# Optimization experiments

Hardware: AMD Instinct MI355X
Metric: run time of the kernel (lower is better)

The kernel has to match this reference:

```python
"""Hybrid bidirectional encoder block (1 layer) with parallel gated token mixers and a PEER channel mixer.

Per layer l:
  h    = RMSNorm(x)
  proj = h @ W_in            single combined projection, columns partitioned into
                             [HGRN2 q | HGRN2 i | HGRN2 f_fwd | HGRN2 f_bwd | HGRN2 out-gate |
                              conv B | conv C | conv h | memory-attn q | 3 merge gates]
  A: bidirectional HGRN2 (4 heads, state 128x128, chunkwise), group RMSNorm, swish output gate
  B: short gated conv  y = B * conv3(C * h), centred depthwise width-3
  M: 4-head cross-attention into 256 memory tokens (mem)
  each branch projected to D_MODEL, merged with per-channel sigmoid gates, one output projection
  x    = x + W_out(sum_n sigmoid(g_n) * W_n(branch_n))
  x    = x + PEER(RMSNorm(x))   8 heads, product keys 128x128 -> 16384 single-neuron experts
  y    = RMSNorm_final(x)
Inputs: x (BATCH, SEQ, D_MODEL), mem (BATCH, 256, D_MODEL), per-layer weights.
Output: (BATCH, SEQ, D_MODEL).
"""
import jax, jax.numpy as jnp
from jax import lax

D_MODEL = 1024
BATCH = 16
SEQ = 2048
DEPTH = 1

EPS = 1e-6
N_MEM = 256
BRANCH_WIDTH = 512
N_BRANCH = 3
HG_HEADS = 4
HG_DK = 128
HG_DV = 128
HG_WIDTH = HG_HEADS * HG_DV
HG_CHUNK = 64
SC_WIDTH = BRANCH_WIDTH
SC_KERNEL = 3
MX_HEADS = 4
MX_HD = 128
MX_WIDTH = MX_HEADS * MX_HD
IN_SPLITS = tuple(BRANCH_WIDTH * i for i in range(1, 10))
IN_COLS = 9 * BRANCH_WIDTH + N_BRANCH * D_MODEL
PEER_HEADS = 8
PEER_NKEYS = 128
PEER_N = PEER_NKEYS * PEER_NKEYS
PEER_DQ = 256
PEER_TOPK = 16
PEER_TOKEN_BLOCK = 128


def rms_norm(x, g):
    xf = x.astype(jnp.float32)
    y = xf * lax.rsqrt(jnp.mean(xf * xf, axis=-1, keepdims=True) + EPS)
    return (y * g.astype(jnp.float32)).astype(x.dtype)


def hgrn2_chunk_scan(q, k, v, log_f):
    """Forward-direction HGRN2 recurrence in chunkwise form (float32).
    S_t = diag(f_t) S_{t-1} + k_t v_t^T,  o_t = S_t^T q_t.
    q, k, log_f: (B, S, H, DK); v: (B, S, H, DV) -> (B, S, H, DV)."""
    B, S, H, _ = q.shape
    C = HG_CHUNK
    n = S // C
    to_chunks = lambda t: t.reshape(B, n, C, H, t.shape[-1]).transpose(0, 3, 1, 2, 4)
    q, k, v, log_f = map(to_chunks, (q, k, v, log_f))
    G = jnp.cumsum(log_f, axis=3)
    G_ref = G[:, :, :, C // 2 - 1:C // 2, :]
    q_r = q * jnp.exp(G - G_ref)
    k_r = k * jnp.exp(G_ref - G)
    scores = jnp.einsum('bhncd,bhnsd->bhncs', q_r, k_r)
    mask = jnp.tril(jnp.ones((C, C), dtype=bool))
    intra = jnp.einsum('bhncs,bhnse->bhnce', jnp.where(mask, scores, 0.0), v)
    G_last = G[:, :, :, -1:, :]
    dS = jnp.einsum('bhncd,bhnce->bhnde', k * jnp.exp(G_last - G), v)
    decay = jnp.exp(G_last[:, :, :, 0, :])

    def step(S_prev, inp):
        dS_c, dec_c = inp
        return dec_c[..., None] * S_prev + dS_c, S_prev

    S0 = jnp.zeros((B, H, q.shape[-1], v.shape[-1]), jnp.float32)
    _, S_start = lax.scan(step, S0, (jnp.moveaxis(dS, 2, 0), jnp.moveaxis(decay, 2, 0)))
    S_start = jnp.moveaxis(S_start, 0, 2)
    inter = jnp.einsum('bhncd,bhnde->bhnce', q * jnp.exp(G), S_start)
    o = intra + inter
    return o.transpose(0, 2, 3, 1, 4).reshape(B, S, H, v.shape[-1])


def hgrn2_direction(q, v, z, lb, reverse):
    """One scan direction with its own forget-gate logits z and lower bound lb."""
    B, S = z.shape[:2]
    zf = z.astype(jnp.float32)
    log_f = jnp.log(lb + (1.0 - lb) * jax.nn.sigmoid(zf))
    k = (1.0 - lb) * jax.nn.sigmoid(-zf)
    heads = lambda t: t.reshape(B, S, HG_HEADS, HG_DK)
    args = (heads(q), heads(k), v.reshape(B, S, HG_HEADS, HG_DV), heads(log_f))
    if reverse:
        args = tuple(jnp.flip(t, axis=1) for t in args)
    o = hgrn2_chunk_scan(*args)
    return jnp.flip(o, axis=1) if reverse else o


def token_mixers(h, mem, w_in, lb, hg_norm_g, sc_conv_w, mem_norm_g, w_mem_kv, w_branch, w_out):
    B, S, _ = h.shape
    proj = h @ w_in
    hq, hi, hf_fwd, hf_bwd, hg, sb, sc, sh, mq, gates = jnp.split(proj, IN_SPLITS, axis=-1)

    q = jax.nn.silu(hq.astype(jnp.float32))
    v = hi.astype(jnp.float32)
    o = hgrn2_direction(q, v, hf_fwd, lb[0], False) + hgrn2_direction(q, v, hf_bwd, lb[1], True)
    o = o * lax.rsqrt(jnp.mean(o * o, axis=-1, keepdims=True) + EPS)
    y_hg = (o.reshape(B, S, HG_WIDTH) * hg_norm_g.astype(jnp.float32)
            * jax.nn.silu(hg.astype(jnp.float32))).astype(h.dtype)

    u = sc * sh
    conv = lax.conv_general_dilated(u, sc_conv_w[:, None, :], window_strides=(1,), padding='SAME',
                                    dimension_numbers=('NWC', 'WIO', 'NWC'),
                                    feature_group_count=SC_WIDTH)
    y_sc = sb * conv

    m = rms_norm(mem, mem_norm_g)
    mk, mv = jnp.split(m @ w_mem_kv, 2, axis=-1)
    qh = mq.reshape(B, S, MX_HEADS, MX_HD)
    kh = mk.reshape(B, N_MEM, MX_HEADS, MX_HD)
    vh = mv.reshape(B, N_MEM, MX_HEADS, MX_HD)
    logits = jnp.einsum('bshd,bmhd->bhsm', qh, kh).astype(jnp.float32) * (MX_HD ** -0.5)
    p = jax.nn.softmax(logits, axis=-1).astype(h.dtype)
    y_mx = jnp.einsum('bhsm,bmhd->bshd', p, vh).reshape(B, S, MX_WIDTH)

    branches = jnp.stack([y_hg, y_sc, y_mx], axis=2)
    projected = jnp.einsum('bsnc,ncd->bsnd', branches, w_branch)
    gate = jax.nn.sigmoid(gates.reshape(B, S, N_BRANCH, D_MODEL))
    merged = jnp.sum(gate * projected, axis=2)
    return merged @ w_out


def peer(h, w_q, sub_keys, u, v):
    """Product-key retrieval over PEER_N single-neuron experts."""
    B, S, D = h.shape
    T = B * S
    hf = h.reshape(T, D)
    q = (hf @ w_q).reshape(T, PEER_HEADS, 2, PEER_DQ // 2).astype(jnp.float32)
    s = jnp.einsum('thpd,hpkd->thpk', q, sub_keys.astype(jnp.float32))
    top_s, top_i = lax.top_k(s, PEER_TOPK)
    cand_s = (top_s[:, :, 0, :, None] + top_s[:, :, 1, None, :]).reshape(T, PEER_HEADS, -1)
    cand_i = (top_i[:, :, 0, :, None] * PEER_NKEYS + top_i[:, :, 1, None, :]).reshape(T, PEER_HEADS, -1)
    best_s, best_pos = lax.top_k(cand_s, PEER_TOPK)
    expert_idx = jnp.take_along_axis(cand_i, best_pos, axis=-1)
    gate = jax.nn.softmax(best_s, axis=-1).astype(h.dtype)

    nb = T // PEER_TOKEN_BLOCK

    def block(args):
        xb, idxb, gb = args
        ub = jnp.take(u, idxb, axis=0)
        act = jax.nn.gelu(jnp.einsum('td,thkd->thk', xb, ub), approximate=False)
        vb = jnp.take(v, idxb, axis=0)
        return jnp.einsum('thk,thkd->td', gb * act, vb)

    out = lax.map(block, (hf.reshape(nb, PEER_TOKEN_BLOCK, D),
                          expert_idx.reshape(nb, PEER_TOKEN_BLOCK, PEER_HEADS, PEER_TOPK),
                          gate.reshape(nb, PEER_TOKEN_BLOCK, PEER_HEADS, PEER_TOPK)))
    return out.reshape(B, S, D)


def setup_inputs(seed: int = 0) -> dict:
    key = jax.random.key(seed)
    ks = jax.random.split(key, 20)
    f32 = jnp.float32
    nrm = lambda k, shape, scale: jax.random.normal(k, shape, f32) * scale
    gain = lambda k, shape: 1.0 + 0.05 * jax.random.normal(k, shape, f32)
    return {
        "x": nrm(ks[0], (BATCH, SEQ, D_MODEL), 1.0),
        "mem": nrm(ks[1], (BATCH, N_MEM, D_MODEL), 1.0),
        "norm_mix_g": gain(ks[2], (DEPTH, D_MODEL)),
        "w_in": nrm(ks[3], (DEPTH, D_MODEL, IN_COLS), D_MODEL ** -0.5),
        "hg_lb": nrm(ks[4], (DEPTH + 1, 2, HG_WIDTH), 0.1),
        "hg_norm_g": gain(ks[5], (DEPTH, HG_WIDTH)),
        "sc_conv_w": nrm(ks[6], (DEPTH, SC_KERNEL, SC_WIDTH), SC_KERNEL ** -0.5),
        "mem_norm_g": gain(ks[7], (DEPTH, D_MODEL)),
        "w_mem_kv": nrm(ks[8], (DEPTH, D_MODEL, 2 * MX_WIDTH), D_MODEL ** -0.5),
        "w_branch": nrm(ks[9], (DEPTH, N_BRANCH, BRANCH_WIDTH, D_MODEL), BRANCH_WIDTH ** -0.5),
        "w_out": nrm(ks[10], (DEPTH, D_MODEL, D_MODEL), D_MODEL ** -0.5),
        "norm_ffn_g": gain(ks[11], (DEPTH, D_MODEL)),
        "peer_w_q": nrm(ks[12], (DEPTH, D_MODEL, PEER_HEADS * PEER_DQ), D_MODEL ** -0.5),
        "peer_sub_keys": nrm(ks[13], (DEPTH, PEER_HEADS, 2, PEER_NKEYS, PEER_DQ // 2), (PEER_DQ // 2) ** -0.5),
        "peer_u": nrm(ks[14], (DEPTH, PEER_N, D_MODEL), D_MODEL ** -0.5),
        "peer_v": nrm(ks[15], (DEPTH, PEER_N, D_MODEL), D_MODEL ** -0.5),
        "final_norm_g": gain(ks[16], (D_MODEL,)),
    }


def reference(x, mem, norm_mix_g, w_in, hg_lb, hg_norm_g, sc_conv_w, mem_norm_g, w_mem_kv,
              w_branch, w_out, norm_ffn_g, peer_w_q, peer_sub_keys, peer_u, peer_v, final_norm_g):
    lb_table = jnp.cumsum(jax.nn.softmax(hg_lb.astype(jnp.float32), axis=0), axis=0)
    for l in range(DEPTH):
        h = rms_norm(x, norm_mix_g[l])
        x = x + token_mixers(h, mem, w_in[l], lb_table[l], hg_norm_g[l], sc_conv_w[l],
                             mem_norm_g[l], w_mem_kv[l], w_branch[l], w_out[l])
        h = rms_norm(x, norm_ffn_g[l])
        x = x + peer(h, peer_w_q[l], peer_sub_keys[l], peer_u[l], peer_v[l])
    return rms_norm(x, final_norm_g)
```

## Files before the change

kernel.hip:

```cpp
#include <hip/hip_runtime.h>
#include <cstdio>
#include <cstdint>

#ifndef MK_N_LAUNCHES
#define MK_N_LAUNCHES 1
#endif

#define LAS __attribute__((address_space(3)))
#define GAS __attribute__((address_space(1)))
typedef unsigned short bf16;
typedef short bf16x8 __attribute__((ext_vector_type(8)));
typedef short s16x4 __attribute__((ext_vector_type(4)));
typedef short v4i16_t __attribute__((ext_vector_type(4)));
typedef float f32x2 __attribute__((ext_vector_type(2)));
typedef float f32x4 __attribute__((ext_vector_type(4)));
typedef float f32x16 __attribute__((ext_vector_type(16)));
typedef unsigned u32x2 __attribute__((ext_vector_type(2)));
typedef unsigned u32x4 __attribute__((ext_vector_type(4)));
typedef __bf16 bf16x2_t __attribute__((ext_vector_type(2)));
typedef GAS unsigned gu32;
#define RLX_AGENT __ATOMIC_RELAXED, __HIP_MEMORY_SCOPE_AGENT
#define DI __device__ __forceinline__

constexpr int D_MODEL = 1024, BATCH = 16, SEQ = 2048, T_ALL = BATCH * SEQ;
// ... 745 lines not shown
        float y[8];
#pragma unroll
        for (int k = 0; k < 4; ++k) {
            const float w0l = k < 2 ? wa0[2 * k] : wa1[2 * k - 4], w0h = k < 2 ? wa0[2 * k + 1] : wa1[2 * k - 3];
            const float w1l = k < 2 ? wb0[2 * k] : wb1[2 * k - 4], w1h = k < 2 ? wb0[2 * k + 1] : wb1[2 * k - 3];
            const float w2l = k < 2 ? wc0[2 * k] : wc1[2 * k - 4], w2h = k < 2 ? wc0[2 * k + 1] : wc1[2 * k - 3];
            y[2 * k]     = bflo(sb[k]) * (w0l * (bflo(c0[k]) * bflo(h0[k])) + w1l * (bflo(c1[k]) * bflo(h1[k])) + w2l * (bflo(c2[k]) * bflo(h2[k])));
            y[2 * k + 1] = bfhi(sb[k]) * (w0h * (bfhi(c0[k]) * bfhi(h0[k])) + w1h * (bfhi(c1[k]) * bfhi(h1[k])) + w2h * (bfhi(c2[k]) * bfhi(h2[k]))); }
        u32x4 o; o.x = cvtpk(y[0], y[1]); o.y = cvtpk(y[2], y[3]); o.z = cvtpk(y[4], y[5]); o.w = cvtpk(y[6], y[7]);
        *(u32x4*)(ysc + (size_t)t * 512 + c8 * 8) = o;
    }
}

DI unsigned ord_key(float v, int idx) { unsigned u = __builtin_bit_cast(unsigned, v); u ^= (u >> 31) ? 0xFFFFFFFFu : 0x80000000u; return (u & 0xFFFFFF80u) | (unsigned)(127 - idx); }
DI float key_val(unsigned k) { unsigned u = k & 0xFFFFFF80u; u = (u & 0x80000000u) ? (u ^ 0x80000000u) : ~u; return __builtin_bit_cast(float, u); }
DI float dot2bf(unsigned a, unsigned b, float c) { return __builtin_amdgcn_fdot2_f32_bf16(__builtin_bit_cast(bf16x2_t, a), __builtin_bit_cast(bf16x2_t, b), c, false); }
DI float dot8(const u32x4& a, const u32x4& b, float c) { c = dot2bf(a.x, b.x, c); c = dot2bf(a.y, b.y, c); c = dot2bf(a.z, b.z, c); return dot2bf(a.w, b.w, c); }
__host__ __device__ constexpr int cand_off(int i) { return i == 0 ? 0 : i == 1 ? 16 : i == 2 ? 24 : i == 3 ? 29 : i == 4 ? 33 : i == 5 ? 36 : i == 6 ? 38 : i == 7 ? 40 : 34 + i; }
__host__ __device__ constexpr int cand_i(int c) { return c < 16 ? 0 : c < 24 ? 1 : c < 29 ? 2 : c < 33 ? 3 : c < 36 ? 4 : c < 38 ? 5 : c < 40 ? 6 : c < 42 ? 7 : c - 34; }
__host__ __device__ constexpr int cand_pos(int c) { return cand_i(c) * 16 + (c - cand_off(cand_i(c))); }

#define PEER_CE(i, j) do { const unsigned hi_ = max(k[i], k[j]), lo_ = min(k[i], k[j]); k[i] = hi_; k[j] = lo_; } while (0)
DI void peer_topk_first(const float* srow, LAS float* ssc, LAS int* six, int lane) {
    const int gq = lane >> 4, li = lane & 15;
    const float* sl = srow + (gq >> 1) * 256 + (gq & 1) * 128 + li * 8;
    f32x4 nva = *(const f32x4*)sl, nvb = *(const f32x4*)(sl + 4);
#pragma unroll 1
    for (int hp = 0; hp < 4; ++hp) {
        const f32x4 va = nva, vb = nvb;
        if (hp < 3) { nva = *(const f32x4*)(sl + 512 * (hp + 1)); nvb = *(const f32x4*)(sl + 512 * (hp + 1) + 4); }
        unsigned k[8];
        k[0] = ord_key(va.x, li * 8 + 0); k[1] = ord_key(va.y, li * 8 + 1); k[2] = ord_key(va.z, li * 8 + 2); k[3] = ord_key(va.w, li * 8 + 3);
        k[4] = ord_key(vb.x, li * 8 + 4); k[5] = ord_key(vb.y, li * 8 + 5); k[6] = ord_key(vb.z, li * 8 + 6); k[7] = ord_key(vb.w, li * 8 + 7);
        PEER_CE(0, 1); PEER_CE(2, 3); PEER_CE(4, 5); PEER_CE(6, 7); PEER_CE(0, 2); PEER_CE(1, 3); PEER_CE(4, 6); PEER_CE(5, 7); PEER_CE(1, 2); PEER_CE(5, 6);
        PEER_CE(0, 4); PEER_CE(1, 5); PEER_CE(2, 6); PEER_CE(3, 7); PEER_CE(2, 4); PEER_CE(3, 5); PEER_CE(1, 2); PEER_CE(3, 4); PEER_CE(5, 6);
        unsigned mine = 0u;
#pragma unroll
        for (int rd = 0; rd < 16; ++rd) {
            const unsigned m = row_max16(k[0]);
            mine = (li == rd) ? m : mine;
            const bool wn = (k[0] == m);
            k[0] = wn ? k[1] : k[0]; k[1] = wn ? k[2] : k[1]; k[2] = wn ? k[3] : k[2]; k[3] = wn ? k[4] : k[3];
            k[4] = wn ? k[5] : k[4]; k[5] = wn ? k[6] : k[5]; k[6] = wn ? k[7] : k[6]; k[7] = wn ? 0u : k[7];
        }
        const int o = ((2 * hp + (gq >> 1)) * 2 + (gq & 1)) * 16 + li;
        ssc[o] = key_val(mine); six[o] = 127 - (int)(mine & 127u);
    }
}
DI void peer_topk_second(const LAS float* ssc, const LAS int* six, LAS int* widx, LAS float* wgate, int lane, int emask, int hd_lo, int hd_hi) {
    const int ci = cand_i(lane), cj = lane - cand_off(ci); const bool cvalid = lane < 50;
    const int a16 = (lane ^ 16) << 2, a32 = (lane ^ 32) << 2;
#pragma unroll 2
    for (int hd = hd_lo; hd < hd_hi; ++hd) {
        const float a = ssc[(hd * 2) * 16 + ci], bq = ssc[(hd * 2 + 1) * 16 + cj];
        const int ia = six[(hd * 2) * 16 + ci], ib = six[(hd * 2 + 1) * 16 + cj];
        const float cs = a + bq;
        unsigned ck = __builtin_bit_cast(unsigned, cs); ck ^= (ck >> 31) ? 0xFFFFFFFFu : 0x80000000u; ck = cvalid ? ((ck & ~63u) | (unsigned)(63 - lane)) : 0u;
        int rank = 0;
#pragma unroll
        for (int c2 = 0; c2 < 50; ++c2) { const unsigned k2 = (unsigned)__builtin_amdgcn_readlane((int)ck, c2); rank += (int)(k2 > ck); }
        const bool sel = cvalid && rank < 16;
        const float mx = __builtin_bit_cast(float, __builtin_amdgcn_readlane(__builtin_bit_cast(int, cs), 0));
        const float ev = sel ? __builtin_amdgcn_exp2f((cs - mx) * 1.4426950408889634f) : 0.f;
        float sum = row_sum16(ev); sum += bperm_f(a16, sum); sum += bperm_f(a32, sum);
        if (sel) { widx[hd * 16 + rank] = ((ia * 128 + ib) & emask) * 512  ; wgate[hd * 16 + rank] = ev * __builtin_amdgcn_rcpf(sum); }
    }
}
#undef PEER_CE

constexpr float PEER_QSTEP = 0.35f;
constexpr float PEER_U_SCALE = 32.0f / PEER_QSTEP;
constexpr float PEER_UF4_SCALE = 64.0f;
constexpr float PEER_H4_SCALE = 2.0f;
#ifndef PROBE_SKIP
#define PROBE_SKIP 0
#endif
#define PSKIP(b) ((PROBE_SKIP >> (b)) & 1 && dry)
#ifndef PROBE_NODMA
#define PROBE_NODMA 0
#endif
#ifndef PROBE_EMASK
#define PROBE_EMASK 16383
#endif
#ifndef PEER_VARIANT
#define PEER_VARIANT 0
#endif
#ifndef PEER_R
#define PEER_R 16
#endif
#if PEER_R == 32
#define PEER_RM4 28
#elif PEER_R == 16
#define PEER_RM4 12
#elif PEER_R == 64
#define PEER_RM4 60
#endif
constexpr int PEER_NPROD = 2, PEER_NCONS = 8 - PEER_NPROD, PEER_CPP = PEER_NCONS / PEER_NPROD;
constexpr int PEER_NQ = 2 * PEER_NCONS;
#ifndef PEER_HP
#define PEER_HP 5
#endif
constexpr int PEER_SLOT_BYTES = 3072;
constexpr int PEER_FLAG_OFF = PEER_NQ * PEER_SLOT_BYTES, PEER_PRIV_OFF = PEER_FLAG_OFF + 64, PEER_PRIV_BYTES = 2560, PEER_RING_OFF = 53248;
static_assert(PEER_PRIV_OFF + PEER_NCONS * PEER_PRIV_BYTES <= PEER_RING_OFF && PEER_RING_OFF + PEER_NCONS * PEER_R * 1024 <= MISC_OFF && PEER_R <= 64 && (PEER_R & (PEER_R - 1)) == 0 && PEER_NCONS % PEER_NPROD == 0, "PEER LDS map");
DI void glds16(const void* gsrc, unsigned lds_dst) { unsigned keep;
    asm volatile("s_mov_b32 %0, m0\n\ts_mov_b32 m0, %2\n\ts_nop 0\n\tglobal_load_lds_dwordx4 %1, off\n\ts_mov_b32 m0, %0" : "=&s"(keep) : "v"(gsrc), "s"(lds_dst) : "memory"); }
DI void glds16s(const void* sbase, unsigned voff, unsigned lds_dst) { unsigned keep;
    asm volatile("s_mov_b32 %0, m0\n\ts_mov_b32 m0, %3\n\ts_nop 0\n\tglobal_load_lds_dwordx4 %1, %2\n\ts_mov_b32 m0, %0" : "=&s"(keep) : "v"(voff), "s"(sbase), "s"(lds_dst) : "memory"); }
DI void glds16s_x4(const void* sbase, unsigned v0, unsigned v1, unsigned v2, unsigned v3, unsigned lds_dst) { unsigned keep;
    asm volatile("s_mov_b32 %0, m0\n\ts_mov_b32 m0, %6\n\ts_nop 0\n\tglobal_load_lds_dwordx4 %1, %5\n\tglobal_load_lds_dwordx4 %2, %5 offset:1024\n\tglobal_load_lds_dwordx4 %3, %5 offset:2048\n\tglobal_load_lds_dwordx4 %4, %5 offset:3072\n\ts_mov_b32 m0, %0"
                 : "=&s"(keep) : "v"(v0), "v"(v1), "v"(v2), "v"(v3), "s"(sbase), "s"(lds_dst) : "memory"); }
#define PEER_STR2(x) #x
#define PEER_STR(x) PEER_STR2(x)
typedef int i32x4 __attribute__((ext_vector_type(4)));
typedef int i32x8 __attribute__((ext_vector_type(8)));
DI void peer_phase(Frame& F, int tg, bool dry) {
    F.refresh();
    __syncthreads();
    const int lane = F.lane, wv = F.wave;
    volatile LAS unsigned* flags = (volatile LAS unsigned*)(F.lds + PEER_FLAG_OFF);
    if (F.tid <= PEER_NQ) flags[F.tid] = 0u;
    __syncthreads();
    const int NPG = F.G * PEER_NPROD;
    if (wv < PEER_NPROD) {
        const int pg = F.vcu * PEER_NPROD + wv;
        int i = 0;
        for (int tl = pg; tl < TG; tl += NPG, ++i) {
            float tch0 = 0.f;
            if (tl + NPG < TG) tch0 = ((const float*)(F.ws + WS_S) + (size_t)(tl + NPG) * 2048)[lane * 32];
            const int q = PEER_NPROD * i + wv, slot = q % PEER_NQ;
            LAS float* ssc = (LAS float*)(F.lds + slot * PEER_SLOT_BYTES); LAS int* six = (LAS int*)(F.lds + slot * PEER_SLOT_BYTES + 1024);
            while (flags[slot] != 0u) __builtin_amdgcn_s_sleep(2);
            asm volatile("" ::: "memory");
            if (!PSKIP(0)) peer_topk_first((const float*)(F.ws + WS_S) + (size_t)tl * 2048, ssc, six, lane);
            if (PEER_HP > 0 && !PSKIP(1)) peer_topk_second(ssc, six, (LAS int*)(F.lds + slot * PEER_SLOT_BYTES + 2048), (LAS float*)(F.lds + slot * PEER_SLOT_BYTES + 2560), lane, dry ? PROBE_EMASK : 16383, 0, PEER_HP);
            asm volatile("s_waitcnt lgkmcnt(0)" :: "v"(tch0) : "memory");
            if (lane == 0) flags[slot] = (unsigned)q + 1u;
        }
    } else {
        const unsigned char* Ub = F.ws + WS_U; const unsigned char* Vb = F.ws + WS_V; const unsigned lo16 = 16u * (unsigned)(lane & 31);
        const int a16 = (lane ^ 16) << 2, a32 = (lane ^ 32) << 2; const int grp = lane >> 4;
        const int cidx = wv - PEER_NPROD;
        LAS int* sidx = (LAS int*)(F.lds + PEER_PRIV_OFF + cidx * PEER_PRIV_BYTES); LAS float* sgate = (LAS float*)(F.lds + PEER_PRIV_OFF + cidx * PEER_PRIV_BYTES + 512);
        LAS unsigned char* ring = F.lds + PEER_RING_OFF + cidx * (PEER_R * 1024);
        const unsigned ringb = (unsigned)(uintptr_t)ring;
        LAS unsigned char* hrow = F.lds + PEER_PRIV_OFF + cidx * PEER_PRIV_BYTES + 1536;
        unsigned usw[4];
#pragma unroll
        for (int q = 0; q < 4; ++q) usw[q] = 16u * (unsigned)((lane & 31) ^ (2 * q + (lane >> 5))) + (4096u - 1024u * q);
        const LAS unsigned char* uadr[4];
#pragma unroll
        for (int j = 0; j < 4; ++j) uadr[j] = ring + (lane & 15) * 512 + 64 * (j ^ ((lane & 15) >> 2)) + 16 * (grp ^ (lane & 3));
        const int NQTOK = PEER_NPROD * (TG / NPG);
        for (;;) {
            int q = 0;
            if (lane == 0) q = (int)__hip_atomic_fetch_add((LAS unsigned*)(F.lds + PEER_FLAG_OFF) + PEER_NQ, 1u, __ATOMIC_RELAXED, __HIP_MEMORY_SCOPE_WORKGROUP);
            q = __builtin_amdgcn_readfirstlane(q);
            if (q >= NQTOK) break;
            const int tl = F.vcu * PEER_NPROD + (q % PEER_NPROD) + (q / PEER_NPROD) * NPG;
            const size_t t = (size_t)tg * TG + tl;
            float tch1 = 0.f, tch2 = 0.f, tch3 = 0.f;
            if (q + PEER_NCONS < NQTOK) { const int qn = q + PEER_NCONS; const size_t tn = (size_t)tg * TG + F.vcu * PEER_NPROD + (qn % PEER_NPROD) + (qn / PEER_NPROD) * NPG; tch1 = (F.out + tn * 1024)[(lane & 31) * 32];
                tch2 = ((const float*)((const bf16*)(F.ws + WS_XG) + tn * 1024))[(lane & 15) * 32]; tch3 = ((const float*)(F.ws + WS_SSP) + tn * 16)[lane & 15]; }
            const f32x4* sp = (const f32x4*)((const float*)(F.ws + WS_SSP) + t * 16);
            const f32x4 s0 = sp[0], s1 = sp[1], s2 = sp[2], s3 = sp[3];
            const float ssx = ((s0[0] + s0[1]) + (s0[2] + s0[3])) + ((s1[0] + s1[1]) + (s1[2] + s1[3])) + ((s2[0] + s2[1]) + (s2[2] + s2[3])) + ((s3[0] + s3[1]) + (s3[2] + s3[3]));
            const float hs = __builtin_amdgcn_rsqf(ssx * (1.0f / 1024.0f) + EPS) * PEER_H4_SCALE;
            { const bf16* xr = (const bf16*)(F.ws + WS_XG) + t * 1024 + 16 * lane; const u32x4 w0 = *(const u32x4*)xr, w1 = *(const u32x4*)(xr + 8);
              u32x2 hq;
              hq.x = __builtin_amdgcn_cvt_scalef32_pk_fp4_f32(0u, bflo(w0[0]) * hs, bfhi(w0[0]) * hs, 1.0f, 0); hq.x = __builtin_amdgcn_cvt_scalef32_pk_fp4_f32(hq.x, bflo(w0[1]) * hs, bfhi(w0[1]) * hs, 1.0f, 1);
              hq.x = __builtin_amdgcn_cvt_scalef32_pk_fp4_f32(hq.x, bflo(w0[2]) * hs, bfhi(w0[2]) * hs, 1.0f, 2); hq.x = __builtin_amdgcn_cvt_scalef32_pk_fp4_f32(hq.x, bflo(w0[3]) * hs, bfhi(w0[3]) * hs, 1.0f, 3);
              hq.y = __builtin_amdgcn_cvt_scalef32_pk_fp4_f32(0u, bflo(w1[0]) * hs, bfhi(w1[0]) * hs, 1.0f, 0); hq.y = __builtin_amdgcn_cvt_scalef32_pk_fp4_f32(hq.y, bflo(w1[1]) * hs, bfhi(w1[1]) * hs, 1.0f, 1);
              hq.y = __builtin_amdgcn_cvt_scalef32_pk_fp4_f32(hq.y, bflo(w1[2]) * hs, bfhi(w1[2]) * hs, 1.0f, 2); hq.y = __builtin_amdgcn_cvt_scalef32_pk_fp4_f32(hq.y, bflo(w1[3]) * hs, bfhi(w1[3]) * hs, 1.0f, 3);
              *(LAS u32x2*)(hrow + 8 * lane) = hq; }
            const float ascale = 1.0f / (PEER_H4_SCALE * PEER_UF4_SCALE);
            const int slot = q % PEER_NQ;
            while (flags[slot] != (unsigned)q + 1u) __builtin_amdgcn_s_sleep(2);
            asm volatile("" ::: "memory");
            if (PEER_HP > 0) { if (lane < 16 * PEER_HP) { sidx[lane] = ((const LAS int*)(F.lds + slot * PEER_SLOT_BYTES + 2048))[lane]; sgate[lane] = ((const LAS float*)(F.lds + slot * PEER_SLOT_BYTES + 2560))[lane]; }
                if (PEER_HP > 4 && lane < 16 * PEER_HP - 64) { sidx[64 + lane] = ((const LAS int*)(F.lds + slot * PEER_SLOT_BYTES + 2048))[64 + lane]; sgate[64 + lane] = ((const LAS float*)(F.lds + slot * PEER_SLOT_BYTES + 2560))[64 + lane]; } }
            if (PEER_HP < 8 && !PSKIP(1)) peer_topk_second((const LAS float*)(F.lds + slot * PEER_SLOT_BYTES), (const LAS int*)(F.lds + slot * PEER_SLOT_BYTES + 1024), sidx, sgate, lane, dry ? PROBE_EMASK : 16383, PEER_HP, 8);
            asm volatile("s_waitcnt lgkmcnt(0)" ::: "memory");
            if (lane == 0) flags[slot] = 0u;
#define PEER_ISSUE4V(pp0) do { if (PROBE_NODMA && dry) break; const int pp_ = (pp0); const LAS int* ip_ = sidx + 2 * (pp_ & 63) + (lane >> 5); \
                const unsigned v0_ = (unsigned)ip_[0] + lo16 + 4096u, v1_ = (unsigned)ip_[2] + lo16 + 3072u, v2_ = (unsigned)ip_[4] + lo16 + 2048u, v3_ = (unsigned)ip_[6] + lo16 + 1024u; \
                glds16s_x4(Vb - 4096, v0_, v1_, v2_, v3_, (unsigned)__builtin_amdgcn_readfirstlane((int)(ringb + (unsigned)(pp_ & (PEER_R - 1)) * 1024u))); } while (0)
#define PEER_ISSUE4U(pp0, hi8) do { if (PROBE_NODMA && dry) break; const int pp_ = (pp0); const LAS int* ip_ = sidx + 2 * pp_ + (lane >> 5); \
                const unsigned v0_ = (unsigned)ip_[0] + (usw[0] ^ (hi8)), v1_ = (unsigned)ip_[2] + (usw[1] ^ (hi8)), v2_ = (unsigned)ip_[4] + (usw[2] ^ (hi8)), v3_ = (unsigned)ip_[6] + (usw[3] ^ (hi8)); \
                glds16s_x4(Ub - 4096, v0_, v1_, v2_, v3_, (unsigned)__builtin_amdgcn_readfirstlane((int)(ringb + (unsigned)(pp_ & (PEER_R - 1)) * 1024u))); } while (0)
            PEER_ISSUE4U(0, 0u); PEER_ISSUE4U(4, 128u); PEER_ISSUE4U(8, 0u); PEER_ISSUE4U(12, 128u);
            i32x4 hA[8];
#pragma unroll
            for (int ks = 0; ks < 8; ++ks) hA[ks] = *(const LAS i32x4*)(hrow + 64 * ks + 16 * grp);
            float dotA = 0.f, dotB = 0.f;
#pragma unroll 1
            for (int tp = PSKIP(2) ? 4 : 0; tp < 4; ++tp) {
#pragma unroll
                for (int par = 0; par < 2; ++par) { const int tt = 2 * tp + par;
                    asm volatile("s_waitcnt vmcnt(8)" ::: "memory");
                    f32x4 acc = {0.f, 0.f, 0.f, 0.f};
#pragma unroll
                    for (int ks = 0; ks < 8; ++ks) { const i32x4 b_ = *(const LAS i32x4*)(uadr[ks & 3] + 256 * (ks >> 2) + 8192 * par);
                        const i32x8 b8_ = {b_.x, b_.y, b_.z, b_.w, 0, 0, 0, 0};
                        const i32x8 a8_ = {hA[ks].x, hA[ks].y, hA[ks].z, hA[ks].w, 0, 0, 0, 0};
                        acc = __builtin_amdgcn_mfma_scale_f32_16x16x128_f8f6f4(a8_, b8_, acc, 4  , 4  , 0, 127, 0, 127); }
                    dotA = (tt == grp) ? acc[0] : dotA; dotB = (tt == grp + 4) ? acc[0] : dotB;
                    __builtin_amdgcn_sched_barrier(0);
                    if (tp < 3) { PEER_ISSUE4U(8 * tt + 16, 0u); PEER_ISSUE4U(8 * tt + 20, 128u); } else { PEER_ISSUE4V(64 + 8 * par); PEER_ISSUE4V(64 + 8 * par + 4); }
                    __builtin_amdgcn_sched_barrier(0); }
            }
            unsigned loA, hiA, loB, hiB; float bscA, bscB;
            { const float av = dotA * ascale, bv = dotB * ascale;
              const float cA = sgate[lane] * (0.5f * av * (1.0f + erff(av * 0.70710678118654752f))), cB = sgate[64 + lane] * (0.5f * bv * (1.0f + erff(bv * 0.70710678118654752f)));
              const float mxA = __builtin_bit_cast(float, row_max16(__builtin_bit_cast(unsigned, fabsf(cA)))), mxB = __builtin_bit_cast(float, row_max16(__builtin_bit_cast(unsigned, fabsf(cB))));
              const float qsA = mxA > 0.f ? 7.0f * __builtin_amdgcn_rcpf(mxA) : 0.f, qsB = mxB > 0.f ? 7.0f * __builtin_amdgcn_rcpf(mxB) : 0.f;
              const unsigned cqA = ((unsigned)(int)__builtin_rintf(cA * qsA) & 15u) << (4 * (lane & 7)), cqB = ((unsigned)(int)__builtin_rintf(cB * qsB) & 15u) << (4 * (lane & 7));
              loA = (lane & 8) ? 0u : cqA; hiA = (lane & 8) ? cqA : 0u; loB = (lane & 8) ? 0u : cqB; hiB = (lane & 8) ? cqB : 0u;
              loA |= dpp_u<0xB1>(loA); loA |= dpp_u<0x4E>(loA); loA |= dpp_u<0x141>(loA); loA |= dpp_u<0x140>(loA);
              hiA |= dpp_u<0xB1>(hiA); hiA |= dpp_u<0x4E>(hiA); hiA |= dpp_u<0x141>(hiA); hiA |= dpp_u<0x140>(hiA);
              loB |= dpp_u<0xB1>(loB); loB |= dpp_u<0x4E>(loB); loB |= dpp_u<0x141>(loB); loB |= dpp_u<0x140>(loB);
              hiB |= dpp_u<0xB1>(hiB); hiB |= dpp_u<0x4E>(hiB); hiB |= dpp_u<0x141>(hiB); hiB |= dpp_u<0x140>(hiB);
              bscA = mxA * (1.0f / 7.0f); bscB = mxB * (1.0f / 7.0f); }
            float* xo = F.out + t * 1024 + lane;
            float* xst = dry ? (float*)(F.ws + WS_PROJ + (128u << 20)) + (size_t)tl * 1024 + lane : xo;
            float xa[16];
#pragma unroll
            for (int cb = 0; cb < 16; ++cb) xa[cb] = xo[64 * cb];
            float oacc[16];
#pragma unroll
            for (int cb = 0; cb < 16; ++cb) oacc[cb] = 0.f;
            typedef int i32x2 __attribute__((ext_vector_type(2)));
#pragma unroll 1
            for (int vb = PSKIP(3) ? 8 : 0; vb < 8; ++vb) {
                if (vb < 7) asm volatile("s_waitcnt vmcnt(8)" ::: "memory"); else asm volatile("s_waitcnt vmcnt(0)" ::: "memory");
                const int sl_ = 16 * (vb & 3);
                const int clo = __builtin_amdgcn_readlane((int)(vb < 4 ? loA : loB), sl_), chi = __builtin_amdgcn_readlane((int)(vb < 4 ? hiA : hiB), sl_);
                const float bsc = __builtin_bit_cast(float, __builtin_amdgcn_readlane(__builtin_bit_cast(int, vb < 4 ? bscA : bscB), sl_));
                const LAS unsigned char* rowp = ring + (16 * (vb & 1) + (lane & 15)) * 512 + 8 * (lane >> 4);
#pragma unroll
                for (int cb = 0; cb < 16; ++cb) {
                    const i32x2 tr = __builtin_amdgcn_ds_read_tr4_b64_v2i32((LAS i32x2*)(rowp + 32 * cb));
                    const int ai = __builtin_amdgcn_sdot8(chi, tr.y, __builtin_amdgcn_sdot8(clo, tr.x, 0, false), false);
                    oacc[cb] += (float)ai * bsc;
                }
                if (vb < 6) { PEER_ISSUE4V(64 + 8 * vb + 16); PEER_ISSUE4V(64 + 8 * vb + 20); }
            }
#undef PEER_ISSUE4U
#undef PEER_ISSUE4V
            const float* gfp = F.final_norm_g + lane;
            float ss = 0.f;
#pragma unroll
            for (int cb = 0; cb < 16; ++cb) { xa[cb] = xa[cb] + oacc[cb] * (1.0f / PEER_U_SCALE); ss += xa[cb] * xa[cb]; }
            ss = row_sum16(ss); ss += bperm_f(a16, ss); ss += bperm_f(a32, ss);
            const float rf = __builtin_amdgcn_rsqf(ss * (1.0f / 1024.0f) + EPS);
#pragma unroll
            for (int cb = 0; cb < 16; ++cb) xst[64 * cb] = xa[cb] * rf * gfp[64 * cb];
            asm volatile("" :: "v"(tch1), "v"(tch2), "v"(tch3));
        }
    }
}

DI void convert_uv(Frame& F, int part, int nparts, int cu, int ncu) {
    F.refresh();
    const int gt = cu * 512 + F.tid, NGT = ncu * 512, per = (2 * 16384 * 64) / nparts;
    for (int id = part * per + gt; id < (part + 1) * per; id += NGT) {
        const int which = id >> 20, off = (id & ((1 << 20) - 1)) * 16;
        const float* src = (which ? F.peer_v : F.peer_u) + off; unsigned char* dst = F.ws + (which ? WS_V : WS_U) + off / 2;
        u32x2 o;
        if (which == 0) {
#pragma unroll
            for (int q = 0; q < 2; ++q) { const f32x4 v0 = *(const f32x4*)(src + 8 * q) * PEER_UF4_SCALE, v1 = *(const f32x4*)(src + 8 * q + 4) * PEER_UF4_SCALE;
                unsigned pk = __builtin_amdgcn_cvt_scalef32_pk_fp4_f32(0u, v0.x, v0.y, 1.0f, 0); pk = __builtin_amdgcn_cvt_scalef32_pk_fp4_f32(pk, v0.z, v0.w, 1.0f, 1);
                pk = __builtin_amdgcn_cvt_scalef32_pk_fp4_f32(pk, v1.x, v1.y, 1.0f, 2); pk = __builtin_amdgcn_cvt_scalef32_pk_fp4_f32(pk, v1.z, v1.w, 1.0f, 3); o[q] = pk; }
        } else {
#pragma unroll
            for (int q = 0; q < 2; ++q) { const f32x4 v0 = *(const f32x4*)(src + 8 * q) * PEER_U_SCALE, v1 = *(const f32x4*)(src + 8 * q + 4) * PEER_U_SCALE; unsigned pk = 0u;
#pragma unroll
                for (int k = 0; k < 4; ++k) { pk |= ((unsigned)(int)__builtin_rintf(fminf(fmaxf(v0[k], -7.f), 7.f)) & 15u) << (4 * k); pk |= ((unsigned)(int)__builtin_rintf(fminf(fmaxf(v1[k], -7.f), 7.f)) & 15u) << (16 + 4 * k); }
                o[q] = pk; }
        }
        *(u32x2*)dst = o;
    }
}

constexpr int N_PHASES = 19;
struct Args { const float* in[17]; float* out; unsigned char* ws; int ph_lo, ph_hi; };

__global__ void __launch_bounds__(NWAVES * 64, 2) fwd_kernel(Args args) {
    extern __shared__ __attribute__((aligned(16))) unsigned char lds_raw[];
    Frame F;
    F.lds = (LAS unsigned char*)lds_raw;
    F.tid = threadIdx.x; F.lane = F.tid & 63; F.wave = __builtin_amdgcn_readfirstlane(F.tid >> 6);
    F.G = gridDim.x; { const int bx = blockIdx.x; F.vcu = (F.G % 8 == 0) ? (bx % 8) * (F.G / 8) + bx / 8 : bx; }
    F.x = args.in[0]; F.mem = args.in[1]; F.norm_mix_g = args.in[2]; F.w_in = args.in[3]; F.hg_lb = args.in[4]; F.hg_norm_g = args.in[5]; F.sc_conv_w = args.in[6];
    F.mem_norm_g = args.in[7]; F.w_mem_kv = args.in[8]; F.w_branch = args.in[9]; F.w_out = args.in[10]; F.norm_ffn_g = args.in[11]; F.peer_w_q = args.in[12];
    F.peer_sub_keys = args.in[13]; F.peer_u = args.in[14]; F.peer_v = args.in[15]; F.final_norm_g = args.in[16];
    F.out = args.out; F.ws = args.ws;
    volatile LAS unsigned* MISC = (volatile LAS unsigned*)(F.lds + MISC_OFF);
    for (int u = F.tid; u < (LDS_BYTES - MISC_OFF) / 4; u += NWAVES * 64) MISC[u] = 0u;
    __syncthreads();
    unsigned* barw = (unsigned*)(F.ws + WS_CTL) + CW_BAR;
    XcdBarrier bar; bar.bar = barw; bar.x = 0; bar.st = nullptr;
    const bool one_launch = (args.ph_hi - args.ph_lo) > 1;
    if (one_launch) bar = xcd_barrier_post(barw, MISC + 8);
    const int lo = args.ph_lo, hi = args.ph_hi;
#define IN(k) (lo <= (k) && (k) < hi)
#ifndef PMASK
#define PMASK 0x3ff
#endif
#define PC_(c) ((PMASK >> (c)) & 1)
#ifndef REP_MASK
#define REP_MASK 0
#endif
#define REPS(c) for (int rep_ = 0; rep_ < 1 + 2 * ((REP_MASK >> (c)) & 1); ++rep_)
#define SEAM(k) do { if (IN(k) && IN((k) + 1)) xcd_barrier(bar); } while (0)
    unsigned char* ws = F.ws;
    const int G = F.G, cid = (int)blockIdx.x;

    if (PC_(0) && IN(0)) { REPS(0) p0_prologue(F); } SEAM(0);

#pragma unroll 1
    for (int g = 0; g < NGRP; ++g) {
        const int pb = 1 + 6 * g;
        if (PC_(1) && IN(pb)) REPS(1) {
            pg8::InOrder S; S.init(TG, PC, G, cid); S.H = (const char*)(ws + WS_XG) + (size_t)g * TG * 1024 * 2; S.Win = (const char*)(ws + WS_WIN); S.Mn = (const char*)(ws + WS_MN); S.Wkv = (const char*)(ws + WS_WKV); S.n_extra = (g == 0) ? 64 : 0;
            pg8::EpiIn E{(bf16*)(ws + WS_PROJ), (bf16*)(ws + WS_KMEM), (bf16*)(ws + WS_VT)};
            pg8::gemm_phase<pg8::EpiIn, pg8::InOrder, true, true>(F.lds, pg8::Gemm{1024, 1024, 1024}, S, E);
            if (cid >= 128) convert_uv(F, g, NGRP, cid - 128, G - 128);
        } SEAM(pb);
        if (PC_(2) && IN(pb + 1)) REPS(2) {
            for (int it = F.vcu * 4; it < BG * 4 * NCHUNK; it += G * 4) { for (int k = 0; k < 4; ++k) hgrn_a_item(F, it + k, k < 3); }
            for (int it = F.vcu; it < BG * 4 * 8; it += G) attn_item(F, g, it);
            conv_phase(F);
        } SEAM(pb + 1);
        if (PC_(3) && IN(pb + 2)) { REPS(3) hgrn_scan(F); } SEAM(pb + 2);
        if (PC_(4) && IN(pb + 3)) REPS(4) { for (int it = F.vcu * 4; it < BG * 4 * NCHUNK; it += G * 4) { for (int k = 0; k < 4; ++k) hgrn_c_item(F, it + k, k < 3); } } SEAM(pb + 3);
        if (PC_(5) && IN(pb + 4)) REPS(5) {
            pg8::BranchOrder S; S.init(TG, 1024, G, cid); S.Y = (const char*)(ws + WS_YHG); S.Wb = (const char*)(ws + WS_WBR);
            pg8::EpiBranch E{(const bf16*)(ws + WS_PROJ), (bf16*)(ws + WS_MACC), (bf16*)(ws + WS_MERGED)};
            pg8::gemm_phase<pg8::EpiBranch, pg8::BranchOrder, true, true>(F.lds, pg8::Gemm{512, 512, 512}, S, E);
        } SEAM(pb + 4);
        if (PC_(6) && IN(pb + 5)) REPS(6) {
            pg8::PlainOrder S; S.init(TG, 1024, G, cid); S.A = (const char*)(ws + WS_MERGED); S.Bt = (const char*)(ws + WS_WOUT); S.a_tile = 256 * 1024 * 2; S.b_tile = 256 * 1024 * 2;
            pg8::EpiOut E{F.x + (size_t)g * TG * 1024, F.out + (size_t)g * TG * 1024, (bf16*)(ws + WS_XG) + (size_t)g * TG * 1024, F.norm_ffn_g, (float*)(ws + WS_SSP) + (size_t)g * TG * 16};
            pg8::gemm_phase<pg8::EpiOut, pg8::PlainOrder, true, true>(F.lds, pg8::Gemm{1024, 1024, 1024}, S, E);
        } SEAM(pb + 5);
    }
#pragma unroll 1
    for (int tg = 0; tg < NGRP; ++tg) {
        const int pb = 13 + 3 * tg;
        if (PC_(7) && IN(pb)) REPS(7) {
            pg8::PlainOrder S; S.init(TG, 2048, G, cid); S.A = (const char*)(ws + WS_XG) + (size_t)tg * TG * 1024 * 2; S.Bt = (const char*)(ws + WS_WQ); S.a_tile = 256 * 1024 * 2; S.b_tile = 256 * 1024 * 2;
            pg8::EpiQ E{(bf16*)(ws + WS_Q), 2048, (const float*)(ws + WS_SSP) + (size_t)tg * TG * 16};
            pg8::gemm_phase<pg8::EpiQ, pg8::PlainOrder, true, true>(F.lds, pg8::Gemm{1024, 1024, 1024}, S, E);
        } SEAM(pb);
        if (PC_(8) && IN(pb + 1)) REPS(8) {
            pg8::ScoreOrder S; S.init(TG, 2048, G, cid); S.Q = (const char*)(ws + WS_Q); S.Kbd = (const char*)(ws + WS_KBD);
            pg8::EpiF32 E{(float*)(ws + WS_S), 2048};
            pg8::gemm_phase<pg8::EpiF32, pg8::ScoreOrder, true, true>(F.lds, pg8::Gemm{2048, 256, 256}, S, E);
        } SEAM(pb + 1);
        if (PC_(9) && IN(pb + 2)) { REPS(9) peer_phase(F, tg, rep_ < 2 * ((REP_MASK >> 9) & 1)); } SEAM(pb + 2);
    }
#undef IN
#undef SEAM
}

extern "C" void kernel_launch(void* const* d_in, const int* in_sizes, int n_in, void* d_out, int out_size, void* d_ws, size_t ws_size, hipStream_t stream) {
    static int ready = 0;
    if (ready == 0) {
        if (n_in != 17 || out_size != T_ALL * D_MODEL || ws_size < WS_END) { fprintf(stderr, "kernel_launch: unexpected shapes (n_in %d, out %d, ws %zu)\n", n_in, out_size, ws_size); ready = -1; return; }
        if (hipFuncSetAttribute((const void*)fwd_kernel, hipFuncAttributeMaxDynamicSharedMemorySize, LDS_BYTES) != hipSuccess) { fprintf(stderr, "kernel_launch: hipFuncSetAttribute failed\n"); ready = -1; return; }
        ready = 1;
    }
    if (ready < 0) return;
    (void)hipMemsetAsync((char*)d_ws + WS_CTL, 0, CTL_ZERO_BYTES, stream);
    Args a{};
    for (int i = 0; i < 17; ++i) a.in[i] = (const float*)d_in[i];
    a.out = (float*)d_out; a.ws = (unsigned char*)d_ws;
    const int grid = 256;
#if MK_N_LAUNCHES == 1
    a.ph_lo = 0; a.ph_hi = N_PHASES;
    hipLaunchKernelGGL(fwd_kernel, dim3(grid), dim3(NWAVES * 64), LDS_BYTES, stream, a);
#else
    for (int li = 0; li < N_PHASES; ++li) { a.ph_lo = li; a.ph_hi = li + 1; hipLaunchKernelGGL(fwd_kernel, dim3(grid), dim3(NWAVES * 64), LDS_BYTES, stream, a); }
#endif
}
```

Measured before the change: 2.201 ms.

## Prefetch next PEER token inputs and batch expert DMA issue in consumer loop

The PEER consumer wave now takes the next token ticket and prefetches its sum-of-squares partials and bf16 row during the V accumulation of the current token, instead of loading them at the top of each iteration. Expert row gathers are restructured into 8-wide tile issues with indices preloaded one tile ahead. The final-norm gains are also hoisted into registers once per wave. The aim is to hide global load latency behind compute, at the cost of more live registers and a changed ticket ordering that could alter load balance near the tail.

New measurement: 2.198 ms. No clear change (-0.1%).

```diff
diff --git a/kernel.hip b/kernel.hip
--- a/kernel.hip
+++ b/kernel.hip
@@ -921,21 +921,24 @@
 #pragma unroll
         for (int j = 0; j < 4; ++j) uadr[j] = ring + (lane & 15) * 512 + 64 * (j ^ ((lane & 15) >> 2)) + 16 * (grp ^ (lane & 3));
         const int NQTOK = PEER_NPROD * (TG / NPG);
+        float gf[16];
+#pragma unroll
+        for (int cb = 0; cb < 16; ++cb) gf[cb] = F.final_norm_g[lane + 64 * cb];
+#define PEER_TICKET(qv) do { int q_ = 0; if (lane == 0) q_ = (int)__hip_atomic_fetch_add((LAS unsigned*)(F.lds + PEER_FLAG_OFF) + PEER_NQ, 1u, __ATOMIC_RELAXED, __HIP_MEMORY_SCOPE_WORKGROUP); qv = __builtin_amdgcn_readfirstlane(q_); } while (0)
+#define PEER_TOKEN(qv) ((size_t)tg * TG + (size_t)(F.vcu * PEER_NPROD + ((qv) % PEER_NPROD) + ((qv) / PEER_NPROD) * NPG))
+#define PEER_PREFETCH(qv) do { if ((qv) < NQTOK) { const size_t tp_ = PEER_TOKEN(qv); pssp = ((const float*)(F.ws + WS_SSP) + tp_ * 16)[lane & 15]; \
+                const bf16* xr_ = (const bf16*)(F.ws + WS_XG) + tp_ * 1024 + 16 * lane; pw0 = *(const u32x4*)xr_; pw1 = *(const u32x4*)(xr_ + 8); } } while (0)
+        float pssp = 0.f; u32x4 pw0 = {0u, 0u, 0u, 0u}, pw1 = {0u, 0u, 0u, 0u};
+        int q; PEER_TICKET(q); PEER_PREFETCH(q);
         for (;;) {
-            int q = 0;
-            if (lane == 0) q = (int)__hip_atomic_fetch_add((LAS unsigned*)(F.lds + PEER_FLAG_OFF) + PEER_NQ, 1u, __ATOMIC_RELAXED, __HIP_MEMORY_SCOPE_WORKGROUP);
-            q = __builtin_amdgcn_readfirstlane(q);
             if (q >= NQTOK) break;
             const int tl = F.vcu * PEER_NPROD + (q % PEER_NPROD) + (q / PEER_NPROD) * NPG;
             const size_t t = (size_t)tg * TG + tl;
             float tch1 = 0.f, tch2 = 0.f, tch3 = 0.f;
-            if (q + PEER_NCONS < NQTOK) { const int qn = q + PEER_NCONS; const size_t tn = (size_t)tg * TG + F.vcu * PEER_NPROD + (qn % PEER_NPROD) + (qn / PEER_NPROD) * NPG; tch1 = (F.out + tn * 1024)[(lane & 31) * 32];
+            if (q + PEER_NCONS < NQTOK) { const size_t tn = PEER_TOKEN(q + PEER_NCONS); tch1 = (F.out + tn * 1024)[(lane & 31) * 32];
                 tch2 = ((const float*)((const bf16*)(F.ws + WS_XG) + tn * 1024))[(lane & 15) * 32]; tch3 = ((const float*)(F.ws + WS_SSP) + tn * 16)[lane & 15]; }
-            const f32x4* sp = (const f32x4*)((const float*)(F.ws + WS_SSP) + t * 16);
-            const f32x4 s0 = sp[0], s1 = sp[1], s2 = sp[2], s3 = sp[3];
-            const float ssx = ((s0[0] + s0[1]) + (s0[2] + s0[3])) + ((s1[0] + s1[1]) + (s1[2] + s1[3])) + ((s2[0] + s2[1]) + (s2[2] + s2[3])) + ((s3[0] + s3[1]) + (s3[2] + s3[3]));
-            const float hs = __builtin_amdgcn_rsqf(ssx * (1.0f / 1024.0f) + EPS) * PEER_H4_SCALE;
-            { const bf16* xr = (const bf16*)(F.ws + WS_XG) + t * 1024 + 16 * lane; const u32x4 w0 = *(const u32x4*)xr, w1 = *(const u32x4*)(xr + 8);
+            const float hs = __builtin_amdgcn_rsqf(row_sum16(pssp) * (1.0f / 1024.0f) + EPS) * PEER_H4_SCALE;
+            { const u32x4 w0 = pw0, w1 = pw1;
               u32x2 hq;
               hq.x = __builtin_amdgcn_cvt_scalef32_pk_fp4_f32(0u, bflo(w0[0]) * hs, bfhi(w0[0]) * hs, 1.0f, 0); hq.x = __builtin_amdgcn_cvt_scalef32_pk_fp4_f32(hq.x, bflo(w0[1]) * hs, bfhi(w0[1]) * hs, 1.0f, 1);
               hq.x = __builtin_amdgcn_cvt_scalef32_pk_fp4_f32(hq.x, bflo(w0[2]) * hs, bfhi(w0[2]) * hs, 1.0f, 2); hq.x = __builtin_amdgcn_cvt_scalef32_pk_fp4_f32(hq.x, bflo(w0[3]) * hs, bfhi(w0[3]) * hs, 1.0f, 3);
@@ -951,13 +954,15 @@
             if (PEER_HP < 8 && !PSKIP(1)) peer_topk_second((const LAS float*)(F.lds + slot * PEER_SLOT_BYTES), (const LAS int*)(F.lds + slot * PEER_SLOT_BYTES + 1024), sidx, sgate, lane, dry ? PROBE_EMASK : 16383, PEER_HP, 8);
             asm volatile("s_waitcnt lgkmcnt(0)" ::: "memory");
             if (lane == 0) flags[slot] = 0u;
-#define PEER_ISSUE4V(pp0) do { if (PROBE_NODMA && dry) break; const int pp_ = (pp0); const LAS int* ip_ = sidx + 2 * (pp_ & 63) + (lane >> 5); \
-                const unsigned v0_ = (unsigned)ip_[0] + lo16 + 4096u, v1_ = (unsigned)ip_[2] + lo16 + 3072u, v2_ = (unsigned)ip_[4] + lo16 + 2048u, v3_ = (unsigned)ip_[6] + lo16 + 1024u; \
-                glds16s_x4(Vb - 4096, v0_, v1_, v2_, v3_, (unsigned)__builtin_amdgcn_readfirstlane((int)(ringb + (unsigned)(pp_ & (PEER_R - 1)) * 1024u))); } while (0)
-#define PEER_ISSUE4U(pp0, hi8) do { if (PROBE_NODMA && dry) break; const int pp_ = (pp0); const LAS int* ip_ = sidx + 2 * pp_ + (lane >> 5); \
-                const unsigned v0_ = (unsigned)ip_[0] + (usw[0] ^ (hi8)), v1_ = (unsigned)ip_[2] + (usw[1] ^ (hi8)), v2_ = (unsigned)ip_[4] + (usw[2] ^ (hi8)), v3_ = (unsigned)ip_[6] + (usw[3] ^ (hi8)); \
-                glds16s_x4(Ub - 4096, v0_, v1_, v2_, v3_, (unsigned)__builtin_amdgcn_readfirstlane((int)(ringb + (unsigned)(pp_ & (PEER_R - 1)) * 1024u))); } while (0)
-            PEER_ISSUE4U(0, 0u); PEER_ISSUE4U(4, 128u); PEER_ISSUE4U(8, 0u); PEER_ISSUE4U(12, 128u);
+#define PEER_LOADIDX(tile) do { const LAS int* ip_ = sidx + 16 * (tile) + (lane >> 5); _Pragma("unroll") for (int j_ = 0; j_ < 8; ++j_) nx[j_] = (unsigned)ip_[2 * j_]; } while (0)
+#define PEER_ISSUE8U(tile) do { if (PROBE_NODMA && dry) break; const unsigned rs_ = (unsigned)__builtin_amdgcn_readfirstlane((int)(ringb + (unsigned)((tile) & 1) * 8192u)); \
+                glds16s_x4(Ub - 4096, nx[0] + usw[0], nx[1] + usw[1], nx[2] + usw[2], nx[3] + usw[3], rs_); \
+                glds16s_x4(Ub - 4096, nx[4] + (usw[0] ^ 128u), nx[5] + (usw[1] ^ 128u), nx[6] + (usw[2] ^ 128u), nx[7] + (usw[3] ^ 128u), rs_ + 4096u); } while (0)
+#define PEER_ISSUE8V(tile) do { if (PROBE_NODMA && dry) break; const unsigned rs_ = (unsigned)__builtin_amdgcn_readfirstlane((int)(ringb + (unsigned)((tile) & 1) * 8192u)); \
+                glds16s_x4(Vb - 4096, nx[0] + lo16 + 4096u, nx[1] + lo16 + 3072u, nx[2] + lo16 + 2048u, nx[3] + lo16 + 1024u, rs_); \
+                glds16s_x4(Vb - 4096, nx[4] + lo16 + 4096u, nx[5] + lo16 + 3072u, nx[6] + lo16 + 2048u, nx[7] + lo16 + 1024u, rs_ + 4096u); } while (0)
+            unsigned nx[8];
+            PEER_LOADIDX(0); PEER_ISSUE8U(0); PEER_LOADIDX(1); PEER_ISSUE8U(1); PEER_LOADIDX(2);
             i32x4 hA[8];
 #pragma unroll
             for (int ks = 0; ks < 8; ++ks) hA[ks] = *(const LAS i32x4*)(hrow + 64 * ks + 16 * grp);
@@ -975,7 +980,8 @@
                         acc = __builtin_amdgcn_mfma_scale_f32_16x16x128_f8f6f4(a8_, b8_, acc, 4  , 4  , 0, 127, 0, 127); }
                     dotA = (tt == grp) ? acc[0] : dotA; dotB = (tt == grp + 4) ? acc[0] : dotB;
                     __builtin_amdgcn_sched_barrier(0);
-                    if (tp < 3) { PEER_ISSUE4U(8 * tt + 16, 0u); PEER_ISSUE4U(8 * tt + 20, 128u); } else { PEER_ISSUE4V(64 + 8 * par); PEER_ISSUE4V(64 + 8 * par + 4); }
+                    if (tp < 3) PEER_ISSUE8U(tt + 2); else PEER_ISSUE8V(tt + 2);
+                    PEER_LOADIDX((tt + 3) & 7);
                     __builtin_amdgcn_sched_barrier(0); }
             }
             unsigned loA, hiA, loB, hiB; float bscA, bscB;
@@ -995,6 +1001,8 @@
             float xa[16];
 #pragma unroll
             for (int cb = 0; cb < 16; ++cb) xa[cb] = xo[64 * cb];
+            const bool early = q + 2 * PEER_NCONS < NQTOK;
+            int qn = 0; if (early) { PEER_TICKET(qn); PEER_PREFETCH(qn); }
             float oacc[16];
 #pragma unroll
             for (int cb = 0; cb < 16; ++cb) oacc[cb] = 0.f;
@@ -1012,19 +1020,21 @@
                     const int ai = __builtin_amdgcn_sdot8(chi, tr.y, __builtin_amdgcn_sdot8(clo, tr.x, 0, false), false);
                     oacc[cb] += (float)ai * bsc;
                 }
-                if (vb < 6) { PEER_ISSUE4V(64 + 8 * vb + 16); PEER_ISSUE4V(64 + 8 * vb + 20); }
+                if (vb < 6) { PEER_ISSUE8V(vb + 2); PEER_LOADIDX((vb + 3) & 7); }
             }
-#undef PEER_ISSUE4U
-#undef PEER_ISSUE4V
-            const float* gfp = F.final_norm_g + lane;
+#undef PEER_ISSUE8U
+#undef PEER_ISSUE8V
+#undef PEER_LOADIDX
             float ss = 0.f;
 #pragma unroll
             for (int cb = 0; cb < 16; ++cb) { xa[cb] = xa[cb] + oacc[cb] * (1.0f / PEER_U_SCALE); ss += xa[cb] * xa[cb]; }
             ss = row_sum16(ss); ss += bperm_f(a16, ss); ss += bperm_f(a32, ss);
             const float rf = __builtin_amdgcn_rsqf(ss * (1.0f / 1024.0f) + EPS);
 #pragma unroll
-            for (int cb = 0; cb < 16; ++cb) xst[64 * cb] = xa[cb] * rf * gfp[64 * cb];
+            for (int cb = 0; cb < 16; ++cb) xst[64 * cb] = xa[cb] * rf * gf[cb];
             asm volatile("" :: "v"(tch1), "v"(tch2), "v"(tch3));
+            if (!early) { PEER_TICKET(qn); PEER_PREFETCH(qn); }
+            q = qn;
         }
     }
 }
```
